# Kernel tuning notes

Measured on AMD Instinct MI355X. Metric: run time of the kernel, lower is better.

Reference implementation:

```python
"""One inference step (DEPTH layers) of a hybrid decoder trunk: Griffin-style parallel gated merge of
a causal multi-scale pooling mixer (PoolFormer) and a multi-scale retention mixer (RetNet), each
widened with a SiLU gate path, wrapped in sandwich RMSNorm and adaLN shift/scale/gate conditioning.

Inputs:
  x_prompt  (BATCH, SEQ, D_MODEL)           new sequences, positions 0..SEQ-1
  x_sample  (DEC_BATCH, DEC_SEQ, D_MODEL)   new tokens at positions PAST_LEN..PAST_LEN+DEC_SEQ-1
  state_pool (DEPTH, DEC_BATCH, POOL_BUF, D_POOL)       last 15 pooling-branch input rows
  state_ret  (DEPTH, DEC_BATCH, N_HEADS, HEAD_DK, HEAD_DV) retention recurrent state
  c_prompt (BATCH, D_MODEL), c_sample (DEC_BATCH, D_MODEL)  conditioning vectors
  weights (leading DEPTH axis)
Returns tuple:
  (y_prompt (BATCH, SEQ, D_MODEL),
   y_sample (DEC_BATCH, DEC_SEQ, D_MODEL),
   new_state_pool_prompt (DEPTH, BATCH, POOL_BUF, D_POOL),
   new_state_ret_prompt  (DEPTH, BATCH, N_HEADS, HEAD_DK, HEAD_DV),
   new_state_pool_sample (DEPTH, DEC_BATCH, POOL_BUF, D_POOL),
   new_state_ret_sample  (DEPTH, DEC_BATCH, N_HEADS, HEAD_DK, HEAD_DV))
"""
import jax, jax.numpy as jnp
from jax import lax

D_MODEL = 2048
BATCH = 4
SEQ = 2048
DEPTH = 1
DEC_BATCH = 128
DEC_SEQ = 1
PAST_LEN = 16384

D_POOL = D_MODEL // 2
POOL_WINDOWS = (2, 4, 8, 16)
POOL_GROUPS = len(POOL_WINDOWS)
POOL_GROUP_DIM = D_POOL // POOL_GROUPS
POOL_BUF = max(POOL_WINDOWS) - 1
N_HEADS = 8
HEAD_DK = D_MODEL // 16
HEAD_DV = D_MODEL // 8
D_QK = N_HEADS * HEAD_DK
D_V = N_HEADS * HEAD_DV
CHUNK = 128
ROPE_BASE = 10000.0
EPS = 1e-6
D_IN = 2 * D_POOL + 2 * D_QK + 2 * D_V
SPLITS = (D_POOL, 2 * D_POOL, 2 * D_POOL + D_QK, 2 * D_POOL + 2 * D_QK, 2 * D_POOL + 2 * D_QK + D_V)


def rmsnorm(x, g):
    xf = x.astype(jnp.float32)
    xf = xf * lax.rsqrt(jnp.mean(xf * xf, axis=-1, keepdims=True) + EPS)
    return xf * g.astype(jnp.float32)


def rotary(x, start):
    T = x.shape[1]
    half = HEAD_DK // 2
    inv = ROPE_BASE ** (-jnp.arange(half, dtype=jnp.float32) / half)
    pos = start + jnp.arange(T, dtype=jnp.float32)
    ang = pos[:, None] * inv[None, :]
    cos = jnp.cos(ang)[None, :, None, :]
    sin = jnp.sin(ang)[None, :, None, :]
    x1, x2 = x[..., :half], x[..., half:]
    return jnp.concatenate([x1 * cos - x2 * sin, x1 * sin + x2 * cos], axis=-1)


def pool_mixer(xa, buf, start, pool_w, pool_scale):
    B, T, _ = xa.shape
    P = POOL_BUF
    ext = jnp.concatenate([buf.astype(jnp.float32), xa.astype(jnp.float32)], axis=1)
    cs = jnp.concatenate([jnp.zeros((B, 1, D_POOL), jnp.float32), jnp.cumsum(ext, axis=1)], axis=1)
    pos = start + jnp.arange(T)
    outs = []
    for g, w in enumerate(POOL_WINDOWS):
        sl = slice(g * POOL_GROUP_DIM, (g + 1) * POOL_GROUP_DIM)
        win = cs[:, P + 1:P + 1 + T, sl] - cs[:, P + 1 - w:P + 1 - w + T, sl]
        cnt = jnp.minimum(pos + 1, w).astype(jnp.float32)[None, :, None]
        outs.append(win / cnt - ext[:, P:, sl])
    pooled = jnp.stack(outs, axis=2)
    mixed = jnp.einsum('btgc,gcd->btgd', pooled, pool_w).reshape(B, T, D_POOL) * pool_scale
    return mixed, ext[:, -POOL_BUF:]


def retention(q, k, v, S0):
    B, H, T, _ = q.shape
    C = min(CHUNK, T)
    NC = T // C
    lg = jnp.log1p(-jnp.power(2.0, -5.0 - jnp.arange(N_HEADS, dtype=jnp.float32)))
    idx = jnp.arange(C, dtype=jnp.float32)
    diff = idx[:, None] - idx[None, :]
    dmask = jnp.where(diff[None] >= 0, jnp.exp(jnp.maximum(diff, 0.0)[None] * lg[:, None, None]), 0.0)
    q_dec = jnp.exp((idx + 1.0)[None, :] * lg[:, None])[..., None]
    k_dec = jnp.exp((C - 1.0 - idx)[None, :] * lg[:, None])[..., None]
    chunk_dec = jnp.exp(C * lg)[:, None, None]

    def to_chunks(a):
        return jnp.moveaxis(a.reshape(B, H, NC, C, a.shape[-1]), 2, 0)

    def step(S, inp):
        qc, kc, vc = inp
        scores = jnp.einsum('bhld,bhmd->bhlm', qc, kc) * dmask
        o = jnp.einsum('bhlm,bhmv->bhlv', scores, vc) + jnp.einsum('bhld,bhdv->bhlv', qc * q_dec, S)
        S = chunk_dec * S + jnp.einsum('bhld,bhlv->bhdv', kc * k_dec, vc)
        return S, o

    S, o = lax.scan(step, S0, (to_chunks(q), to_chunks(k), to_chunks(v)))
    o = jnp.moveaxis(o, 0, 2).reshape(B, H, T, HEAD_DV)
    return o, S


def mixer_layer(x, c, buf, S0, start, ada_w, ada_b, g_pre, g_post, w_in, pool_w, pool_scale,
                gn_g, w_a_proj, w_b_proj, w_merge, b_merge, w_out):
    B, T, _ = x.shape
    mod = jax.nn.silu(c.astype(jnp.float32)) @ ada_w + ada_b
    shift, scale, gate = jnp.split(mod, 3, axis=-1)
    h = rmsnorm(x, g_pre) * (1.0 + scale[:, None]) + shift[:, None]
    z = h @ w_in
    a_x, a_g, q, k, v, b_g = jnp.split(z, SPLITS, axis=-1)
    y_a, new_buf = pool_mixer(a_x, buf, start, pool_w, pool_scale)
    y_a = y_a * jax.nn.silu(a_g)
    q = rotary(q.reshape(B, T, N_HEADS, HEAD_DK), start)
    k = rotary(k.reshape(B, T, N_HEADS, HEAD_DK), start) * (HEAD_DK ** -0.5)
    v = v.reshape(B, T, N_HEADS, HEAD_DV)
    o, S = retention(q.transpose(0, 2, 1, 3), k.transpose(0, 2, 1, 3), v.transpose(0, 2, 1, 3),
                     S0.astype(jnp.float32))
    o = o.transpose(0, 2, 1, 3)
    mu = jnp.mean(o, axis=-1, keepdims=True)
    var = jnp.mean(jnp.square(o - mu), axis=-1, keepdims=True)
    o = (o - mu) * lax.rsqrt(var + EPS) * gn_g
    y_b = o.reshape(B, T, D_V) * jax.nn.silu(b_g)
    ya = y_a @ w_a_proj
    yb = y_b @ w_b_proj
    gates = jax.nn.sigmoid(h @ w_merge + b_merge)
    g_a, g_b = jnp.split(gates, 2, axis=-1)
    out = rmsnorm((g_a * ya + g_b * yb) @ w_out, g_post)
    y = x.astype(jnp.float32) + gate[:, None] * out
    return y.astype(x.dtype), new_buf.astype(buf.dtype), S.astype(S0.dtype)


def setup_inputs(seed: int = 0) -> dict:
    key = jax.random.key(seed)
    ks = jax.random.split(key, 20)
    f32 = jnp.float32
    nrm = lambda k, shape, s: jax.random.normal(k, shape, f32) * s
    D = D_MODEL
    return {
        'x_prompt': nrm(ks[0], (BATCH, SEQ, D), 1.0),
        'x_sample': nrm(ks[1], (DEC_BATCH, DEC_SEQ, D), 1.0),
        'state_pool': nrm(ks[2], (DEPTH, DEC_BATCH, POOL_BUF, D_POOL), 1.0),
        'state_ret': nrm(ks[3], (DEPTH, DEC_BATCH, N_HEADS, HEAD_DK, HEAD_DV), 0.5),
        'c_prompt': nrm(ks[4], (BATCH, D), 1.0),
        'c_sample': nrm(ks[5], (DEC_BATCH, D), 1.0),
        'ada_w': nrm(ks[6], (DEPTH, D, 3 * D), 0.5 * D ** -0.5),
        'ada_b': nrm(ks[7], (DEPTH, 3 * D), 0.02),
        'g_pre': 1.0 + nrm(ks[8], (DEPTH, D), 0.02),
        'g_post': 1.0 + nrm(ks[9], (DEPTH, D), 0.02),
        'w_in': nrm(ks[10], (DEPTH, D, D_IN), D ** -0.5),
        'pool_w': nrm(ks[11], (DEPTH, POOL_GROUPS, POOL_GROUP_DIM, POOL_GROUP_DIM), POOL_GROUP_DIM ** -0.5),
        'pool_scale': 1.0 + nrm(ks[12], (DEPTH, D_POOL), 0.02),
        'gn_g': 1.0 + nrm(ks[13], (DEPTH, N_HEADS, HEAD_DV), 0.02),
        'w_a_proj': nrm(ks[14], (DEPTH, D_POOL, D), D_POOL ** -0.5),
        'w_b_proj': nrm(ks[15], (DEPTH, D_V, D), D_V ** -0.5),
        'w_merge': nrm(ks[16], (DEPTH, D, 2 * D), D ** -0.5),
        'b_merge': nrm(ks[17], (DEPTH, 2 * D), 0.02),
        'w_out': nrm(ks[18], (DEPTH, D, D), D ** -0.5),
    }


def reference(x_prompt, x_sample, state_pool, state_ret, c_prompt, c_sample, ada_w, ada_b, g_pre, g_post,
              w_in, pool_w, pool_scale, gn_g, w_a_proj, w_b_proj, w_merge, b_merge, w_out):
    xp, xs = x_prompt, x_sample
    pool_p, ret_p, pool_s, ret_s = [], [], [], []
    for l in range(DEPTH):
        params = (ada_w[l], ada_b[l], g_pre[l], g_post[l], w_in[l], pool_w[l], pool_scale[l], gn_g[l],
                  w_a_proj[l], w_b_proj[l], w_merge[l], b_merge[l], w_out[l])
        buf0 = jnp.zeros((xp.shape[0], POOL_BUF, D_POOL), state_pool.dtype)
        S00 = jnp.zeros((xp.shape[0], N_HEADS, HEAD_DK, HEAD_DV), state_ret.dtype)
        xp, bp, sp = mixer_layer(xp, c_prompt, buf0, S00, 0, *params)
        xs, bs, ss = mixer_layer(xs, c_sample, state_pool[l], state_ret[l], PAST_LEN, *params)
        pool_p.append(bp)
        ret_p.append(sp)
        pool_s.append(bs)
        ret_s.append(ss)
    new_pool_prompt = jnp.stack(pool_p, axis=0)
    new_ret_prompt = jnp.stack(ret_p, axis=0)
    new_pool_sample = jnp.stack(pool_s, axis=0)
    new_ret_sample = jnp.stack(ret_s, axis=0)
    return (xp, xs, new_pool_prompt, new_ret_prompt, new_pool_sample, new_ret_sample)
```

## Files before the change

### kernel.hip

```cpp
#include <hip/hip_runtime.h>
#include <cstdio>
#include <cstdint>

#ifndef PH_MASK
#define PH_MASK 255
#endif
#ifndef REP_PHASE
#define REP_PHASE -1
#define REP_N 1
#endif
#ifndef MK_N_LAUNCHES
#define MK_N_LAUNCHES 1
#endif

namespace pg8 {
#define PG8_LAS __attribute__((address_space(3)))
typedef unsigned short bf16_t;
typedef short bf16x8 __attribute__((ext_vector_type(8)));
typedef float f32x4 __attribute__((ext_vector_type(4)));
typedef unsigned u32x4 __attribute__((ext_vector_type(4)));
typedef unsigned u32x2 __attribute__((ext_vector_type(2)));
constexpr int BM = 256, BK = 64, HALF = 128, HTB = HALF * BK * 2  , STAGE_BYTES = 8 * HTB, NXCD = 8, WGM = 8;

__host__ __device__ __forceinline__ int lds_byte(int r, int c) { const int st = (r >> 4) * 2 + (c >> 5), rr = r & 15, cc = c & 31, ob = rr * 64 + cc * 2; return st * 1024 + (ob ^ (((ob >> 9) & 1) << 5)); }
// ... 380 lines not shown
        }
    }
    template <int NM> __device__ __forceinline__ void mid(pg8::f32x4 (&)[NM][2], int, int, int) const {}
};
struct EpiPool {
    static constexpr bool PERM = true; static constexpr int MID_T = 0;
    bf16* Y; const bf16* Z; const float* pscale;
    template <int NM> __device__ __forceinline__ void core(const pg8::f32x4 (&a)[NM][2], int row0, int cs, int fq) const {
        using namespace pg8;
        const int col = cs + 8 * fq;
        const f32x4 ps0 = *(const f32x4*)(pscale + col), ps1 = *(const f32x4*)(pscale + col + 4);
#pragma unroll
        for (int m = 0; m < NM; ++m) {
            const int row = row0 + m * 16;
            const u32x4 g = *(const u32x4*)(Z + (size_t)row * LDZ + ZC_AG + col);
            f32x4 v0 = a[m][0] * ps0, v1 = a[m][1] * ps1;
            v0[0] *= bf_lo(g.x); v0[1] *= bf_hi(g.x); v0[2] *= bf_lo(g.y); v0[3] *= bf_hi(g.y);
            v1[0] *= bf_lo(g.z); v1[1] *= bf_hi(g.z); v1[2] *= bf_lo(g.w); v1[3] *= bf_hi(g.w);
            u32x4 w; w.x = cvt_pk_bf16(v0[0], v0[1]); w.y = cvt_pk_bf16(v0[2], v0[3]); w.z = cvt_pk_bf16(v1[0], v1[1]); w.w = cvt_pk_bf16(v1[2], v1[3]);
            *(u32x4*)(Y + (size_t)row * LDY + col) = w;
        }
    }
    template <int NM> __device__ __forceinline__ void mid(pg8::f32x4 (&)[NM][2], int, int, int) const {}
};
struct EpiMerge {
    static constexpr bool PERM = true; static constexpr int MID_T = 16;
    bf16* O; const bf16* Z;
    template <int NM> __device__ __forceinline__ void mid(pg8::f32x4 (&a)[NM][2], int row0, int cs, int fq) const {
        using namespace pg8;
        const bf16* zb = Z + (size_t)row0 * LDZ + ZC_GA + cs + 8 * fq;
        asm volatile("" : "+v"(zb));
#pragma unroll
        for (int m = 0; m < NM; ++m) {
            const bf16* zr = zb + (size_t)(m * 16) * LDZ;
            const u32x4 ga = *(const u32x4*)zr, gb = *(const u32x4*)(zr + (ZC_GB - ZC_GA));
            f32x4& v0 = a[m][0]; f32x4& v1 = a[m][1];
            v0[0] *= bf_lo(ga.x) * __builtin_amdgcn_rcpf(bf_lo(gb.x)); v0[1] *= bf_hi(ga.x) * __builtin_amdgcn_rcpf(bf_hi(gb.x)); v0[2] *= bf_lo(ga.y) * __builtin_amdgcn_rcpf(bf_lo(gb.y)); v0[3] *= bf_hi(ga.y) * __builtin_amdgcn_rcpf(bf_hi(gb.y));
            v1[0] *= bf_lo(ga.z) * __builtin_amdgcn_rcpf(bf_lo(gb.z)); v1[1] *= bf_hi(ga.z) * __builtin_amdgcn_rcpf(bf_hi(gb.z)); v1[2] *= bf_lo(ga.w) * __builtin_amdgcn_rcpf(bf_lo(gb.w)); v1[3] *= bf_hi(ga.w) * __builtin_amdgcn_rcpf(bf_hi(gb.w));
            if (m & 1) asm volatile("" ::: "memory");
        }
    }
    template <int NM> __device__ __forceinline__ void core(const pg8::f32x4 (&a)[NM][2], int row0, int cs, int fq) const {
        using namespace pg8;
        const int col = cs + 8 * fq;
#pragma unroll
        for (int m = 0; m < NM; ++m) {
            const int row = row0 + m * 16;
            const u32x4 g = *(const u32x4*)(Z + (size_t)row * LDZ + ZC_GB + col);
            f32x4 v0 = a[m][0], v1 = a[m][1];
            v0[0] *= bf_lo(g.x); v0[1] *= bf_hi(g.x); v0[2] *= bf_lo(g.y); v0[3] *= bf_hi(g.y);
            v1[0] *= bf_lo(g.z); v1[1] *= bf_hi(g.z); v1[2] *= bf_lo(g.w); v1[3] *= bf_hi(g.w);
            u32x4 w; w.x = cvt_pk_bf16(v0[0], v0[1]); w.y = cvt_pk_bf16(v0[2], v0[3]); w.z = cvt_pk_bf16(v1[0], v1[1]); w.w = cvt_pk_bf16(v1[2], v1[3]);
            *(u32x4*)(O + (size_t)row * DM + col) = w;
        }
    }
};
struct EpiOut {
    static constexpr bool PERM = false; static constexpr int MID_T = 0;
    float* out; float* ss;
    template <int NM> __device__ __forceinline__ void core(const pg8::f32x4 (&a)[NM][2], int row0, int cs, int fq) const {
        using namespace pg8;
#pragma unroll
        for (int m = 0; m < NM; ++m) {
            const int row = row0 + m * 16;
            float s = 0.f;
#pragma unroll
            for (int n = 0; n < 2; ++n) { const f32x4 v = a[m][n]; s += (v[0] * v[0] + v[1] * v[1]) + (v[2] * v[2] + v[3] * v[3]); }
            s += __shfl_xor(s, 16); s += __shfl_xor(s, 32);
            if (fq == 0) ss[(size_t)row * 64 + (cs >> 5)] = s;
            if (row < MP + MS) {
                float* rowp = out + (row < MP ? O_YP + (size_t)row * DM : O_YS + (size_t)(row - MP) * DM) + cs + 4 * fq;
#pragma unroll
                for (int n = 0; n < 2; ++n) *(f32x4*)(rowp + n * 16) = a[m][n];
            }
        }
    }
    template <int NM> __device__ __forceinline__ void mid(pg8::f32x4 (&)[NM][2], int, int, int) const {}
};

__device__ __forceinline__ int rot_row(int n) { const int L = n & 127, hf = L >> 6, j = L & 63; return (n & ~127) + 32 * (j >> 4) + 8 * ((j >> 2) & 3) + 4 * hf + (j & 3); }
__device__ __forceinline__ void p0_transpose_item(const float* W, int N, bf16* WT, int ldw, int row_off, int koff, int rot_lo, int rot_hi, LAS float* scr, int item, int lane) {
    const int nblk = N / 32, kb = item / nblk, nb = item % nblk, k0 = 64 * kb, n0 = 32 * nb;
#pragma unroll 8
    for (int i = 0; i < 32; ++i) { const int kk = 2 * i + (lane >> 5); scr[kk * 33 + (lane & 31)] = W[(size_t)(k0 + kk) * N + n0 + (lane & 31)]; }
    LDS_WAIT(); asm volatile("" ::: "memory");
    const int c = lane & 7;
#pragma unroll
    for (int j = 0; j < 4; ++j) { const int n = (lane >> 3) + 8 * j; const LAS float* s = scr + (8 * c) * 33 + n;
        v4u o; o.x = pk2(s[0 * 33], s[1 * 33]); o.y = pk2(s[2 * 33], s[3 * 33]); o.z = pk2(s[4 * 33], s[5 * 33]); o.w = pk2(s[6 * 33], s[7 * 33]);
        int nn = n0 + n; if (nn >= rot_lo && nn < rot_hi) nn = rot_row(nn);
        *(GAS v4u*)(WT + (size_t)(row_off + nn) * ldw + koff + k0 + 8 * c) = o; }
    LDS_WAIT(); asm volatile("" ::: "memory");
}
__device__ __forceinline__ void p0_mod_item(Frame& F, int strip) {
    const int n0 = strip * 32, lane = F.lane, fr = lane & 15, fq = lane >> 4, wave = F.wave;
    f32x4 acc[9][2];
#pragma unroll
    for (int a = 0; a < 9; ++a) { acc[a][0] = (f32x4){0.f, 0.f, 0.f, 0.f}; acc[a][1] = (f32x4){0.f, 0.f, 0.f, 0.f}; }
    for (int ks = 0; ks < 8; ++ks) {
        const int k0 = wave * 256 + ks * 32 + 8 * fq;
        bf16x8 bfr[2];
#pragma unroll
        for (int nt = 0; nt < 2; ++nt) {
            float w[8];
#pragma unroll
            for (int j = 0; j < 8; ++j) w[j] = F.ada_w[(size_t)(k0 + j) * 6144 + n0 + 16 * nt + fr];
            v4u p; p.x = pk2(w[0], w[1]); p.y = pk2(w[2], w[3]); p.z = pk2(w[4], w[5]); p.w = pk2(w[6], w[7]);
            bfr[nt] = __builtin_bit_cast(bf16x8, p);
        }
#pragma unroll
        for (int mt = 0; mt < 9; ++mt) {
            const int row = 16 * mt + fr;
            f32x4 a0 = (f32x4){0.f, 0.f, 0.f, 0.f}, a1 = a0;
            if (row < 132) { const float* cp = (row < 4 ? F.c_p + (size_t)row * DM : F.c_s + (size_t)(row - 4) * DM) + k0; a0 = *(const f32x4*)cp; a1 = *(const f32x4*)(cp + 4); }
            v4u p; p.x = pk2(silu_(a0[0]), silu_(a0[1])); p.y = pk2(silu_(a0[2]), silu_(a0[3])); p.z = pk2(silu_(a1[0]), silu_(a1[1])); p.w = pk2(silu_(a1[2]), silu_(a1[3]));
            const bf16x8 afr = __builtin_bit_cast(bf16x8, p);
            acc[mt][0] = __builtin_amdgcn_mfma_f32_16x16x32_bf16(afr, bfr[0], acc[mt][0], 0, 0, 0);
            acc[mt][1] = __builtin_amdgcn_mfma_f32_16x16x32_bf16(afr, bfr[1], acc[mt][1], 0, 0, 0);
        }
    }
    LAS float* red = (LAS float*)F.lds;
    for (int w = 0; w < 8; ++w) {
        if (wave == w) {
#pragma unroll
            for (int mt = 0; mt < 9; ++mt)
#pragma unroll
                for (int nt = 0; nt < 2; ++nt)
#pragma unroll
                    for (int r = 0; r < 4; ++r) { const int idx = (16 * mt + 4 * fq + r) * 32 + 16 * nt + fr; if (w == 0) red[idx] = acc[mt][nt][r]; else red[idx] += acc[mt][nt][r]; }
        }
        __syncthreads();
    }
    for (int i = F.tid; i < 132 * 32; i += NWAVES * 64) { const int r = i >> 5, cc = i & 31; F.mod[(size_t)r * 6144 + n0 + cc] = red[i] + F.ada_b[n0 + cc]; }
    __syncthreads();
}
__device__ __forceinline__ void rope_entry(int prow, int i, float* cosT, float* sinT) {
    double th = 1.0, bs = 0.8659643233600653;
    for (int e = i; e; e >>= 1) { if (e & 1) th *= bs; bs *= bs; }
    const double t2 = th * th; double c = 1.0, s = th, tc = 1.0, ts = th;
#pragma unroll 1
    for (int n = 1; n <= 12; ++n) { tc *= -t2 / (double)((2 * n - 1) * (2 * n)); c += tc; ts *= -t2 / (double)((2 * n) * (2 * n + 1)); s += ts; }
    const int pos = prow < SEQ ? prow : PAST;
    double rc = 1.0, rs = 0.0, bc = c, bn = s;
    for (int e = pos; e; e >>= 1) { if (e & 1) { const double t = rc * bc - rs * bn; rs = rc * bn + rs * bc; rc = t; } const double t = bc * bc - bn * bn; bn = 2.0 * bc * bn; bc = t; }
    cosT[prow * 64 + i] = (float)rc; sinT[prow * 64 + i] = (float)rs;
}
__device__ __forceinline__ void p0_prologue(Frame& F) {
    if (F.vcu < 192) for (int s = F.vcu; s < 192; s += F.G) p0_mod_item(F, s);
    LAS float* scr = (LAS float*)(F.lds + RING_OFF + F.wave * 16384);
    const int gw = F.vcu * NWAVES + F.wave, NGW = F.G * NWAVES;
    constexpr int I_IN = 32 * 256, I_MG = 32 * 128, I_A = 16 * 64, I_B = 32 * 64, I_O = 32 * 64, I_P = 4 * 8;
    constexpr int NITEMS = I_IN + I_MG + I_A + I_B + I_O + 4 * I_P;
    for (int it = gw; it < NITEMS; it += NGW) {
        int r = it;
        if (r < I_IN) { p0_transpose_item(F.w_in, DIN, F.Wcat, DM, 0, 0, ZC_Q, ZC_V, scr, r, F.lane); continue; } r -= I_IN;
        if (r < I_MG) { p0_transpose_item(F.w_merge, 4096, F.Wcat, DM, DIN, 0, 0, 0, scr, r, F.lane); continue; } r -= I_MG;
        if (r < I_A) { p0_transpose_item(F.w_a, DM, F.Wab, LDY, 0, 0, 0, 0, scr, r, F.lane); continue; } r -= I_A;
        if (r < I_B) { p0_transpose_item(F.w_b, DM, F.Wab, LDY, 0, 1024, 0, 0, scr, r, F.lane); continue; } r -= I_B;
        if (r < I_O) { p0_transpose_item(F.w_out, DM, F.Wout, DM, 0, 0, 0, 0, scr, r, F.lane); continue; } r -= I_O;
        { const int g = r / I_P; p0_transpose_item(F.pool_w + (size_t)g * 65536, 256, F.PoolW, 256, g * 256, 0, 0, 0, scr, r % I_P, F.lane); }
    }
    const int gt = F.vcu * (NWAVES * 64) + F.tid, NGT = F.G * NWAVES * 64;
    for (int e = gt; e < 2049 * 64; e += NGT) rope_entry(e >> 6, e & 63, F.ropec, F.ropes);
}

__device__ __forceinline__ void h_row(Frame& F, const float* xrow, const float* modrow, bf16* orow) {
    const GAS f32x4* xr = (const GAS f32x4*)xrow + F.lane;
    f32x4 v[8]; float s = 0.f;
#pragma unroll
    for (int j = 0; j < 8; ++j) { v[j] = xr[64 * j]; s += (v[j].x * v[j].x + v[j].y * v[j].y) + (v[j].z * v[j].z + v[j].w * v[j].w); }
    const float rstd = 1.0f / sqrtf(wave_sum(s) * (1.0f / DM) + EPS);
    GAS v2u* o8 = (GAS v2u*)orow + F.lane;
#pragma unroll
    for (int j = 0; j < 8; ++j) {
        const int col = 4 * F.lane + 256 * j;
        const f32x4 g = *(const f32x4*)(F.g_pre + col), sh = *(const f32x4*)(modrow + col), sc = *(const f32x4*)(modrow + DM + col);
        const f32x4 o = v[j] * rstd * g * (sc + 1.0f) + sh;
        v2u w; w.x = pk2(o.x, o.y); w.y = pk2(o.z, o.w); o8[64 * j] = w;
    }
}

__device__ __forceinline__ unsigned off_a(unsigned row, unsigned ch) { return 2048u * (row >> 3) + 512u * (ch >> 2) + 64u * (row & 7) + 16u * ((ch & 3) ^ ((row >> 2) & 3)); }
struct RowA { unsigned e, d; };
struct TrA { unsigned t0, t1; };
__device__ __forceinline__ RowA row_addr(unsigned lane) { RowA r; r.e = off_a(lane & 31, lane >> 5); r.d = off_a(lane & 31, 2 + (lane >> 5)) - r.e; return r; }
__device__ __forceinline__ TrA tr_addr(unsigned lane) { const unsigned h = lane >> 5, blk = (lane >> 4) & 1, q = (lane & 15) >> 2, p = lane & 3; TrA t;
    t.t0 = off_a(8 * h + q, 2 * blk + (p >> 1)) + 8 * (p & 1); t.t1 = off_a(8 * h + 4 + q, 2 * blk + (p >> 1)) + 8 * (p & 1); return t; }
__device__ __forceinline__ bf16x8 frag_row(const LAS unsigned char* img, const RowA& ra, int s) { return *(const LAS bf16x8*)(img + (ra.e + (unsigned)(s & 1) * ra.d + 512u * (unsigned)(s >> 1))); }
__device__ __forceinline__ bf16x8 frag_tr(const LAS unsigned char* img, const TrA& ta, int c, int ks) {
    const s16x4 lo = __builtin_bit_cast(s16x4, __builtin_amdgcn_ds_read_tr16_b64_v4i16((LAS s16x4*)(img + ta.t0 + 512 * c + 4096 * ks)));
    const s16x4 hi = __builtin_bit_cast(s16x4, __builtin_amdgcn_ds_read_tr16_b64_v4i16((LAS s16x4*)(img + ta.t1 + 512 * c + 4096 * ks)));
    return __builtin_shufflevector(lo, hi, 0, 1, 2, 3, 4, 5, 6, 7);
}
#define MFMA32(a, b, c) __builtin_amdgcn_mfma_f32_32x32x16_bf16((a), (b), (c), 0, 0, 0)
__device__ __forceinline__ int crow(int reg, int h) { return (reg & 3) + 8 * (reg >> 2) + 4 * h; }

__device__ __forceinline__ void ret_ab_unit(Frame& F, int unit) {
    const int bh = unit >> 3, dh = (unit >> 2) & 1, dq = unit & 3, b = bh >> 3, h = bh & 7, lane = fresh_lane(), wave = F.wave, hh = lane >> 5, tid_ = wave * 64 + lane;
    const float lg = lg2gamma(h);
    const float cdec = __builtin_amdgcn_exp2f(128.0f * lg);
    const int di = wave & 1, dj = (wave >> 1) & 1;
    const TrA ta = tr_addr(lane);
    f32x16 acc;
#pragma unroll
    for (int e = 0; e < 16; ++e) acc[e] = 0.f;
    const bf16* Zb = F.Z + (size_t)(b * SEQ) * LDZ;
    v4u r0[4], r1[4];
#define AB_LOAD(c, R) do { _Pragma("unroll") for (int i = 0; i < 2; ++i) { const int n = tid_ + 512 * i, row = n >> 3, ch = n & 7; const bf16* rp = Zb + (size_t)((c) * 128 + row) * LDZ; \
        R[i] = *(const GAS v4u*)(rp + ZC_K + h * DK + dh * 64 + ch * 8); R[2 + i] = *(const GAS v4u*)(rp + ZC_V + h * DV + dq * 64 + ch * 8); } } while (0)
#define AB_STORE(buf, R) do { _Pragma("unroll") for (int i = 0; i < 2; ++i) { const int n = tid_ + 512 * i, row = n >> 3, ch = n & 7; \
        const float d = __builtin_amdgcn_exp2f((float)(127 - row) * lg); v4u kk = R[i]; \
        kk.x = pk2(bflo(kk.x) * d, bfhi(kk.x) * d); kk.y = pk2(bflo(kk.y) * d, bfhi(kk.y) * d); kk.z = pk2(bflo(kk.z) * d, bfhi(kk.z) * d); kk.w = pk2(bflo(kk.w) * d, bfhi(kk.w) * d); \
        const unsigned o = (unsigned)(buf) * 65536u + (unsigned)(row >> 5) * 8192u + off_a(row & 31, ch); \
        *(LAS v4u*)(F.lds + o) = kk; *(LAS v4u*)(F.lds + 32768u + o) = R[2 + i]; } } while (0)
#define AB_STEP(c, RC, RN) do { \
        if ((c) + 2 < 16) AB_LOAD((c) + 2, RC); \
        if (wave < 4) { \
            if ((c) > 0) { v4u w0, w1; w0.x = pk2(acc[0], acc[1]); w0.y = pk2(acc[2], acc[3]); w0.z = pk2(acc[4], acc[5]); w0.w = pk2(acc[6], acc[7]); \
                w1.x = pk2(acc[8], acc[9]); w1.y = pk2(acc[10], acc[11]); w1.z = pk2(acc[12], acc[13]); w1.w = pk2(acc[14], acc[15]); \
                bf16* sn = F.SN + ((((size_t)(bh * 16 + (c)) * 32 + (2 * dh + di) * 8 + (2 * dq + dj)) * 64 + lane) * 16); \
                *(GAS v4u*)sn = w0; *(GAS v4u*)(sn + 8) = w1; } \
            _Pragma("unroll") for (int e = 0; e < 16; ++e) acc[e] *= cdec; \
            const LAS unsigned char* kb = F.lds + ((c) & 1) * 65536; const LAS unsigned char* vb = kb + 32768; \
            _Pragma("unroll") for (int kk = 0; kk < 8; ++kk) acc = MFMA32(frag_tr(kb + (kk >> 1) * 8192, ta, di, kk & 1), frag_tr(vb + (kk >> 1) * 8192, ta, dj, kk & 1), acc); \
        } \
        if ((c) + 1 < 16) AB_STORE(((c) + 1) & 1, RN); \
        __syncthreads(); } while (0)
    AB_LOAD(0, r0); AB_LOAD(1, r1); AB_STORE(0, r0); __syncthreads();
#pragma unroll 1
    for (int c = 0; c < 16; c += 2) { AB_STEP(c, r0, r1); AB_STEP(c + 1, r1, r0); }
#undef AB_LOAD
#undef AB_STORE
#undef AB_STEP
    if (wave < 4) {
        float* so = F.out + O_RP + (size_t)bh * (DK * DV);
        const int dv = 64 * dq + 32 * dj + (lane & 31);
#pragma unroll
        for (int e = 0; e < 16; ++e) so[(size_t)(64 * dh + 32 * di + crow(e, hh)) * DV + dv] = acc[e];
    }
}

__device__ __forceinline__ void pooled_prompt(Frame& F) {
    const int gt = F.vcu * (NWAVES * 64) + F.tid, NGT = F.G * NWAVES * 64;
    for (int it = gt; it < MP * 128; it += NGT) {
        const int row = it >> 7, q = it & 127, t = row & (SEQ - 1), w = 2 << (q >> 5), cnt = (t + 1 < w) ? t + 1 : w;
        const bf16* p = F.Z + (size_t)row * LDZ + ZC_AX + q * 8;
        v4u x[16];
#pragma unroll
        for (int j = 0; j < 16; ++j) x[j] = (j < cnt) ? *(const GAS v4u*)(p - (size_t)j * LDZ) : (v4u){0u, 0u, 0u, 0u};
        float s[8] = {0.f, 0.f, 0.f, 0.f, 0.f, 0.f, 0.f, 0.f};
#pragma unroll
        for (int j = 0; j < 16; ++j) { s[0] += bflo(x[j].x); s[1] += bfhi(x[j].x); s[2] += bflo(x[j].y); s[3] += bfhi(x[j].y); s[4] += bflo(x[j].z); s[5] += bfhi(x[j].z); s[6] += bflo(x[j].w); s[7] += bfhi(x[j].w); }
        const float inv = 1.0f / (float)cnt;
        const float a[8] = {bflo(x[0].x), bfhi(x[0].x), bflo(x[0].y), bfhi(x[0].y), bflo(x[0].z), bfhi(x[0].z), bflo(x[0].w), bfhi(x[0].w)};
        v4u o; o.x = pk2(s[0] * inv - a[0], s[1] * inv - a[1]); o.y = pk2(s[2] * inv - a[2], s[3] * inv - a[3]); o.z = pk2(s[4] * inv - a[4], s[5] * inv - a[5]); o.w = pk2(s[6] * inv - a[6], s[7] * inv - a[7]);
        *(GAS v4u*)(F.POOLED + (size_t)row * DPOOL + q * 8) = o;
    }
}
__device__ __forceinline__ void pooled_sample(Frame& F) {
    const int gt = F.vcu * (NWAVES * 64) + F.tid, NGT = F.G * NWAVES * 64;
    for (int it = gt; it < MS * 128; it += NGT) {
        const int bs = it >> 7, q = it & 127, w = 2 << (q >> 5);
        const v4u x = *(const GAS v4u*)(F.Z + (size_t)(MP + bs) * LDZ + ZC_AX + q * 8);
        float a[8] = {bflo(x.x), bfhi(x.x), bflo(x.y), bfhi(x.y), bflo(x.z), bfhi(x.z), bflo(x.w), bfhi(x.w)}, s[8];
#pragma unroll
        for (int e = 0; e < 8; ++e) s[e] = a[e];
        const float* sp = F.st_pool + (size_t)bs * 15 * DPOOL + q * 8;
        float* op = F.out + O_PS + (size_t)bs * 15 * DPOOL + q * 8;
#pragma unroll
        for (int i = 14; i >= 0; --i) {
            const f32x4 b0 = *(const f32x4*)(sp + (size_t)i * DPOOL), b1 = *(const f32x4*)(sp + (size_t)i * DPOOL + 4);
            if (i >= 1) { *(f32x4*)(op + (size_t)(i - 1) * DPOOL) = b0; *(f32x4*)(op + (size_t)(i - 1) * DPOOL + 4) = b1; }
            if (15 - i < w) { s[0] += b0.x; s[1] += b0.y; s[2] += b0.z; s[3] += b0.w; s[4] += b1.x; s[5] += b1.y; s[6] += b1.z; s[7] += b1.w; }
        }
        const float inv = 1.0f / (float)w;
        v4u o; o.x = pk2(s[0] * inv - a[0], s[1] * inv - a[1]); o.y = pk2(s[2] * inv - a[2], s[3] * inv - a[3]); o.z = pk2(s[4] * inv - a[4], s[5] * inv - a[5]); o.w = pk2(s[6] * inv - a[6], s[7] * inv - a[7]);
        *(GAS v4u*)(F.POOLED + (size_t)(MP + bs) * DPOOL + q * 8) = o;
    }
}
__device__ __forceinline__ void ret_sample_item(Frame& F, int item) {
    const int bs = item >> 3, h = item & 7, lane = F.lane, wave = F.wave, row = MP + bs;
    const float gam = 1.0f - __builtin_amdgcn_exp2f((float)(-5 - h));
    const bf16* zr = F.Z + (size_t)row * LDZ;
    f32x4 v4; { const v2u x = *(const GAS v2u*)(zr + ZC_V + h * DV + 4 * lane); v4 = (f32x4){bflo(x.x), bfhi(x.x), bflo(x.y), bfhi(x.y)}; }
    const float* s0 = F.st_ret + ((size_t)(bs * NH + h) * DK) * DV + 4 * lane;
    float* s1 = F.out + O_RS + ((size_t)(bs * NH + h) * DK) * DV + 4 * lane;
    f32x4 o4 = (f32x4){0.f, 0.f, 0.f, 0.f};
    f32x4 sv[16];
#pragma unroll
    for (int r = 0; r < 16; ++r) sv[r] = *(const f32x4*)(s0 + (size_t)(16 * wave + r) * DV);
#pragma unroll
    for (int r = 0; r < 16; ++r) {
        const int dk = 16 * wave + r;
        const float qd = bf1(zr[ZC_Q + h * DK + dk]), kd = bf1(zr[ZC_K + h * DK + dk]);
        const f32x4 sn = sv[r] * gam + v4 * kd;
        *(f32x4*)(s1 + (size_t)dk * DV) = sn;
        o4 += sn * qd;
    }
    LAS float* part = (LAS float*)(F.lds);
    *(LAS f32x4*)(part + wave * 256 + 4 * lane) = o4;
    __syncthreads();
    if (wave == 0) {
        f32x4 o = *(LAS f32x4*)(part + 4 * lane);
#pragma unroll
        for (int w = 1; w < 8; ++w) o += *(LAS f32x4*)(part + w * 256 + 4 * lane);
        const float mu = wave_sum((o.x + o.y) + (o.z + o.w)) * (1.0f / DV);
        o = o - mu;
        const float var = wave_sum((o.x * o.x + o.y * o.y) + (o.z * o.z + o.w * o.w)) * (1.0f / DV);
        const float rstd = 1.0f / sqrtf(var + EPS);
        const f32x4 g = *(const f32x4*)(F.gn_g + h * DV + 4 * lane);
        const v2u x = *(const GAS v2u*)(zr + ZC_BG + h * DV + 4 * lane);
        o = o * rstd * g; o.x *= bflo(x.x); o.y *= bfhi(x.x); o.z *= bflo(x.y); o.w *= bfhi(x.y);
        v2u wv; wv.x = pk2(o.x, o.y); wv.y = pk2(o.z, o.w);
        *(GAS v2u*)(F.YAB + (size_t)row * LDY + 1024 + h * DV + 4 * lane) = wv;
    }
    __syncthreads();
}

__device__ __forceinline__ void ret_c_unit(Frame& F, int unit) {
    const int bh = unit >> 4, c = unit & 15, b = bh >> 3, h = bh & 7, lane = fresh_lane(), wave = F.wave, hh = lane >> 5, l31 = lane & 31, tid_ = wave * 64 + lane;
    const float lg = lg2gamma(h);
    const int ti = wave & 3, wh = wave >> 2;
    const RowA ra = row_addr(lane); const TrA ta = tr_addr(lane);
    const int rowbase = b * SEQ + c * 128;
    const bf16* Zb = F.Z + (size_t)rowbase * LDZ;
    LAS unsigned char* Qi = F.lds; LAS unsigned char* Ki = F.lds + 32768; LAS unsigned char* Vi = F.lds + 65536;
    {
        v4u rq[4], rk[4], rv[8];
#pragma unroll
        for (int i = 0; i < 4; ++i) { const int n = tid_ + 512 * i, row = n >> 4, ch = n & 15; const bf16* rp = Zb + (size_t)row * LDZ;
            rq[i] = *(const GAS v4u*)(rp + ZC_Q + h * DK + ch * 8); rk[i] = *(const GAS v4u*)(rp + ZC_K + h * DK + ch * 8); }
#pragma unroll
        for (int i = 0; i < 8; ++i) { const int n = tid_ + 512 * i, row = n >> 5, ch = n & 31; rv[i] = *(const GAS v4u*)(Zb + (size_t)row * LDZ + ZC_V + h * DV + ch * 8); }
#pragma unroll
        for (int i = 0; i < 4; ++i) { const int n = tid_ + 512 * i, row = n >> 4, ch = n & 15; const unsigned o = (unsigned)(row >> 5) * 8192u + off_a(row & 31, ch);
            *(LAS v4u*)(Qi + o) = rq[i]; *(LAS v4u*)(Ki + o) = rk[i]; }
#pragma unroll
        for (int i = 0; i < 8; ++i) { const int n = tid_ + 512 * i, row = n >> 5, ch = n & 31;
            *(LAS v4u*)(Vi + (unsigned)((row >> 5) * 2 + (ch >> 4)) * 8192u + off_a(row & 31, ch & 15)) = rv[i]; }
    }
    const bf16* snb = F.SN + (((size_t)(bh * 16 + c) * 32) * 64 + lane) * 16;
    v4u sf[2][2][4];
    if (c > 0) {
#pragma unroll
        for (int i = 0; i < 2; ++i)
#pragma unroll
            for (int s2 = 0; s2 < 2; ++s2)
#pragma unroll
                for (int j = 0; j < 4; ++j) sf[i][s2][j] = *(const GAS v4u*)(snb + (size_t)(i * 8 + 4 * wh + j) * 1024 + 8 * s2);
    }
    __syncthreads();
    f32x16 X[2];
#pragma unroll
    for (int t = 0; t < 2; ++t) {
        const int sj = 2 * wh + t;
#pragma unroll
        for (int e = 0; e < 16; ++e) X[t][e] = 0.f;
        if (sj <= ti) {
#pragma unroll
            for (int ks = 0; ks < 8; ++ks) X[t] = MFMA32(frag_row(Ki + sj * 8192, ra, ks), frag_row(Qi + ti * 8192, ra, ks), X[t]);
        }
    }
    __syncthreads();
#pragma unroll
    for (int t = 0; t < 2; ++t) {
        const int sj = 2 * wh + t;
        if (sj <= ti) {
            const int tt = 32 * ti + l31;
#pragma unroll
            for (int g = 0; g < 4; ++g) {
                float p[4];
#pragma unroll
                for (int e = 0; e < 4; ++e) { const int s = 32 * sj + 8 * g + 4 * hh + e; const float f = __builtin_amdgcn_exp2f(-(float)(s + 1) * lg); p[e] = (s <= tt) ? X[t][4 * g + e] * f : 0.f; }
                v2u w; w.x = pk2(p[0], p[1]); w.y = pk2(p[2], p[3]);
                *(LAS v2u*)(Ki + ti * 8192 + off_a(l31, 4 * sj + g) + 8 * hh) = w;
            }
        }
    }
    f32x16 O[4];
// ... 1 lines not shown
    for (int j = 0; j < 4; ++j)
#pragma unroll
        for (int e = 0; e < 16; ++e) O[j][e] = 0.f;
    const unsigned qb = 2048u * (l31 >> 3) + 64u * (l31 & 7) + 8u * hh, qm = (l31 >> 2) & 3;
    const LAS unsigned char* Qt = Qi + ti * 8192 + qb;
#define QFRAG(i, s2) __builtin_shufflevector(*(const LAS s16x4*)(Qt + 512 * (i) + 16 * ((2 * (s2)) ^ qm)), *(const LAS s16x4*)(Qt + 512 * (i) + 16 * ((2 * (s2) + 1) ^ qm)), 0, 1, 2, 3, 4, 5, 6, 7)
    if (c > 0) {
#pragma unroll
        for (int i = 0; i < 2; ++i)
#pragma unroll
            for (int s2 = 0; s2 < 2; ++s2) { const bf16x8 a = QFRAG(i, s2);
#pragma unroll
                for (int j = 0; j < 4; ++j) O[j] = MFMA32(a, __builtin_bit_cast(bf16x8, sf[i][s2][j]), O[j]); }
#pragma unroll
        for (int i = 0; i < 2; ++i)
#pragma unroll
            for (int s2 = 0; s2 < 2; ++s2)
#pragma unroll
                for (int j = 0; j < 4; ++j) sf[i][s2][j] = *(const GAS v4u*)(snb + (size_t)((i + 2) * 8 + 4 * wh + j) * 1024 + 8 * s2);
    }
    __syncthreads();
    for (int kk = 0; kk < 2 * (ti + 1); ++kk) {
        const bf16x8 a = frag_row(Ki + ti * 8192, ra, kk);
        const LAS unsigned char* vimg = Vi + ((kk >> 1) * 2 + wh) * 8192;
#pragma unroll
        for (int j = 0; j < 4; ++j) O[j] = MFMA32(a, frag_tr(vimg, ta, j, kk & 1), O[j]);
    }
    if (c > 0) {
#pragma unroll
        for (int i = 0; i < 2; ++i)
#pragma unroll
            for (int s2 = 0; s2 < 2; ++s2) { const bf16x8 a = QFRAG(i + 2, s2);
#pragma unroll
                for (int j = 0; j < 4; ++j) O[j] = MFMA32(a, __builtin_bit_cast(bf16x8, sf[i][s2][j]), O[j]); }
    }
#undef QFRAG
    LAS float* st = (LAS float*)(F.lds + STAT_OFF);
    float mu[16], rs[16];
#pragma unroll
    for (int e = 0; e < 16; ++e) {
        const float f = __builtin_amdgcn_exp2f((float)(crow(e, hh) + 32 * ti + 1) * lg);
        float s = 0.f;
#pragma unroll
        for (int j = 0; j < 4; ++j) { O[j][e] *= f; s += O[j][e]; }
        s += __shfl_xor(s, 1); s += __shfl_xor(s, 2); s += __shfl_xor(s, 4); s += __shfl_xor(s, 8); s += __shfl_xor(s, 16);
        if (l31 == 0) st[(32 * ti + crow(e, hh)) * 2 + wh] = s;
    }
    __syncthreads();
#pragma unroll
    for (int e = 0; e < 16; ++e) { const int r = 32 * ti + crow(e, hh); mu[e] = (st[r * 2] + st[r * 2 + 1]) * (1.0f / DV); }
#pragma unroll
    for (int e = 0; e < 16; ++e) {
        float s = 0.f;
#pragma unroll
        for (int j = 0; j < 4; ++j) { O[j][e] -= mu[e]; s += O[j][e] * O[j][e]; }
        s += __shfl_xor(s, 1); s += __shfl_xor(s, 2); s += __shfl_xor(s, 4); s += __shfl_xor(s, 8); s += __shfl_xor(s, 16);
        if (l31 == 0) st[256 + (32 * ti + crow(e, hh)) * 2 + wh] = s;
    }
    __syncthreads();
#pragma unroll
    for (int e = 0; e < 16; ++e) { const int r = 32 * ti + crow(e, hh); rs[e] = 1.0f / sqrtf((st[256 + r * 2] + st[256 + r * 2 + 1]) * (1.0f / DV) + EPS); }
    LAS float* T = (LAS float*)F.lds;
#pragma unroll
    for (int j = 0; j < 4; ++j) {
        const float g = F.gn_g[h * DV + 128 * wh + 32 * j + l31];
#pragma unroll
        for (int e = 0; e < 16; ++e) T[(32 * ti + crow(e, hh)) * 256 + 128 * wh + 32 * j + l31] = O[j][e] * rs[e] * g;
    }
    __syncthreads();
    {
        v4u bg[8];
#pragma unroll
        for (int i = 0; i < 8; ++i) { const int n = tid_ + 512 * i, row = n >> 5, ch = n & 31; bg[i] = *(const GAS v4u*)(Zb + (size_t)row * LDZ + ZC_BG + h * DV + ch * 8); }
#pragma unroll
        for (int i = 0; i < 8; ++i) { const int n = tid_ + 512 * i, row = n >> 5, ch = n & 31;
            const f32x4 t0 = *(const LAS f32x4*)(T + row * 256 + ch * 8), t1 = *(const LAS f32x4*)(T + row * 256 + ch * 8 + 4);
            v4u o; o.x = pk2(t0.x * bflo(bg[i].x), t0.y * bfhi(bg[i].x)); o.y = pk2(t0.z * bflo(bg[i].y), t0.w * bfhi(bg[i].y));
            o.z = pk2(t1.x * bflo(bg[i].z), t1.y * bfhi(bg[i].z)); o.w = pk2(t1.z * bflo(bg[i].w), t1.w * bfhi(bg[i].w));
            *(GAS v4u*)(F.YAB + (size_t)(rowbase + row) * LDY + 1024 + h * DV + ch * 8) = o; }
    }
    __syncthreads();
}

__device__ __forceinline__ void final_row(Frame& F, const float* xrow, float* yrow, const float* ssrow, const float* gaterow) {
    const float s = ssrow[F.lane];
    const float rstd = 1.0f / sqrtf(wave_sum(s) * (1.0f / DM) + EPS);
#pragma unroll
    for (int j = 0; j < 8; ++j) {
        const int col = 4 * F.lane + 256 * j;
        const f32x4 x = *(const f32x4*)(xrow + col), o = *(const f32x4*)(yrow + col), g = *(const f32x4*)(F.g_post + col), gt = *(const f32x4*)(gaterow + col);
        *(f32x4*)(yrow + col) = x + gt * (o * rstd * g);
    }
}

struct Args { const float* in[19]; float* out; unsigned char* ws; int ph_lo, ph_hi; };
constexpr int N_PHASES = 8;
__global__ void __launch_bounds__(NWAVES * 64, 2) hybrid_fwd(Args args) {
    extern __shared__ __attribute__((aligned(16))) unsigned char lds[];
    Frame F;
    F.lds = (LAS unsigned char*)lds;
    F.MISC = (volatile LAS unsigned*)(F.lds + MISC_OFF);
    F.wave = __builtin_amdgcn_readfirstlane((int)threadIdx.x >> 6); F.lane = fresh_lane(); F.tid = F.wave * 64 + F.lane;
    F.G = gridDim.x; { const int bx = blockIdx.x; F.vcu = (F.G % 8 == 0) ? (bx % 8) * (F.G / 8) + bx / 8 : bx; }
    unsigned char* ws = args.ws;
    F.ctl = (gu32*)(ws + WS_CTL);
    F.x_p = args.in[0]; F.x_s = args.in[1]; F.st_pool = args.in[2]; F.st_ret = args.in[3]; F.c_p = args.in[4]; F.c_s = args.in[5]; F.ada_w = args.in[6]; F.ada_b = args.in[7];
    F.g_pre = args.in[8]; F.g_post = args.in[9]; F.w_in = args.in[10]; F.pool_w = args.in[11]; F.pool_scale = args.in[12]; F.gn_g = args.in[13]; F.w_a = args.in[14]; F.w_b = args.in[15];
    F.w_merge = args.in[16]; F.b_merge = args.in[17]; F.w_out = args.in[18]; F.out = args.out;
    F.ropec = (float*)(ws + WS_ROPE); F.ropes = F.ropec + 2049 * 64; F.mod = (float*)(ws + WS_MOD); F.ss = (float*)(ws + WS_SS);
    F.Wcat = (bf16*)(ws + WS_WCAT); F.Wab = (bf16*)(ws + WS_WAB); F.Wout = (bf16*)(ws + WS_WOUT); F.PoolW = (bf16*)(ws + WS_POOLW);
    F.H = (bf16*)(ws + WS_H); F.Z = (bf16*)(ws + WS_Z); F.YAB = (bf16*)(ws + WS_YAB); F.POOLED = (bf16*)(ws + WS_POOLED); F.SN = (bf16*)(ws + WS_SN); F.MB = (bf16*)(ws + WS_MB);
    for (int u = F.tid; u < (LDS_BYTES - LDSCTL_OFF) / 4; u += NWAVES * 64) ((LAS unsigned*)(F.lds + LDSCTL_OFF))[u] = 0u;
    __syncthreads();
    const int lo = args.ph_lo, hi = args.ph_hi;
    XcdBarrier bar; bar.bar = (unsigned*)(F.ctl + CW_BAR); bar.x = 0; bar.st = nullptr; bar.wave = F.wave;
    if (hi - lo > 1) bar = xcd_barrier_post((unsigned*)(F.ctl + CW_BAR), F.MISC + 8, F.wave);
#define IN(k) (lo <= (k) && (k) < hi)
#define PHASE_BEGIN() do { F.lane = fresh_lane(); F.tid = F.wave * 64 + F.lane; } while (0)
#define SEAM(k) do { if (IN(k) && IN((k) + 1)) xcd_barrier(bar); } while (0)
    const int gw = F.vcu * NWAVES + F.wave, NGW = F.G * NWAVES;

    if (((PH_MASK >> 0) & 1) && IN(0)) for (int rep_ = 0; rep_ < (REP_PHASE == 0 ? REP_N : 1); ++rep_) { PHASE_BEGIN(); p0_prologue(F); } SEAM(0);

    if (((PH_MASK >> 1) & 1) && IN(1)) for (int rep_ = 0; rep_ < (REP_PHASE == 1 ? REP_N : 1); ++rep_) { PHASE_BEGIN();
        for (int m = gw; m < MP + MS; m += NGW) {
            const float* xr = m < MP ? F.x_p + (size_t)m * DM : F.x_s + (size_t)(m - MP) * DM;
            const float* mr = F.mod + (size_t)(m < MP ? (m >> 11) : 4 + (m - MP)) * 6144;
            h_row(F, xr, mr, F.H + (size_t)m * DM);
        }
    } SEAM(1);

    if (((PH_MASK >> 2) & 1) && IN(2)) for (int rep_ = 0; rep_ < (REP_PHASE == 2 ? REP_N : 1); ++rep_) { PHASE_BEGIN();
        pg8::Gemm g{F.H, F.Wcat, DM, DM, DM, 0}; pg8::StaticOrder S; S.init(MP, LDZ, F.G, (int)blockIdx.x);
        EpiZ E{F.Z, F.b_merge, F.ropec, F.ropes, F.out + O_PP, F.out + O_PS};
        pg8::gemm_phase<EpiZ, pg8::StaticOrder, true, true>(F.lds + RING_OFF, g, S, E, F.tid);
        PHASE_BEGIN();
        { pg8::Gemm gs{F.H + (size_t)MP * DM, F.Wcat, DM, DM, DM, 0}; pg8::sgemm_phase<EpiZ>(F.lds + RING_OFF, gs, MP, LDZ / 64, F.vcu, F.G, E, F.tid); }
    } SEAM(2);

    if (((PH_MASK >> 3) & 1) && IN(3)) for (int rep_ = 0; rep_ < (REP_PHASE == 3 ? REP_N : 1); ++rep_) { PHASE_BEGIN();
        for (int u = F.vcu; u < 256; u += F.G) ret_ab_unit(F, u);
        PHASE_BEGIN();
        pooled_prompt(F);
        pooled_sample(F);
        PHASE_BEGIN();
        for (int it = F.vcu; it < MS * NH; it += F.G) ret_sample_item(F, it);
    } SEAM(3);

    if (((PH_MASK >> 4) & 1) && IN(4)) for (int rep_ = 0; rep_ < (REP_PHASE == 4 ? REP_N : 1); ++rep_) { PHASE_BEGIN();
        for (int u = F.vcu; u < 512; u += F.G) ret_c_unit(F, u);
        PHASE_BEGIN();
        pg8::Gemm g{F.POOLED, F.PoolW, 256, DPOOL, 256, 512}; pg8::StaticOrder S; S.init(MT, DPOOL, F.G, (int)blockIdx.x);
        EpiPool E{F.YAB, F.Z, F.pool_scale};
        pg8::gemm_phase<EpiPool, pg8::StaticOrder, true, true>(F.lds + RING_OFF, g, S, E, F.tid);
    } SEAM(4);

    if (((PH_MASK >> 5) & 1) && IN(5)) for (int rep_ = 0; rep_ < (REP_PHASE == 5 ? REP_N : 1); ++rep_) { PHASE_BEGIN();
        pg8::Gemm g{F.YAB, F.Wab, LDY, LDY, LDY, 0}; pg8::StaticOrder S; S.init(MP, DM, F.G, (int)blockIdx.x);
        EpiMerge E{F.MB, F.Z};
        pg8::gemm_phase<EpiMerge, pg8::StaticOrder, true, true>(F.lds + RING_OFF, g, S, E, F.tid);
        PHASE_BEGIN();
        { pg8::Gemm gs{F.YAB + (size_t)MP * LDY, F.Wab, LDY, LDY, LDY, 0}; pg8::sgemm_phase<EpiMerge>(F.lds + RING_OFF, gs, MP, DM / 64, F.vcu, F.G, E, F.tid); }
    } SEAM(5);

    if (((PH_MASK >> 6) & 1) && IN(6)) for (int rep_ = 0; rep_ < (REP_PHASE == 6 ? REP_N : 1); ++rep_) { PHASE_BEGIN();
        pg8::Gemm g{F.MB, F.Wout, DM, DM, DM, 0}; pg8::StaticOrder S; S.init(MP, DM, F.G, (int)blockIdx.x);
        EpiOut E{F.out, F.ss};
        pg8::gemm_phase<EpiOut, pg8::StaticOrder, true, true>(F.lds + RING_OFF, g, S, E, F.tid);
        PHASE_BEGIN();
        { pg8::Gemm gs{F.MB + (size_t)MP * DM, F.Wout, DM, DM, DM, 0}; pg8::sgemm_phase<EpiOut>(F.lds + RING_OFF, gs, MP, DM / 64, F.vcu, F.G, E, F.tid); }
    } SEAM(6);

    if (((PH_MASK >> 7) & 1) && IN(7)) for (int rep_ = 0; rep_ < (REP_PHASE == 7 ? REP_N : 1); ++rep_) { PHASE_BEGIN();
        for (int m = gw; m < MP + MS; m += NGW) {
            const float* xr = m < MP ? F.x_p + (size_t)m * DM : F.x_s + (size_t)(m - MP) * DM;
            float* yr = F.out + (m < MP ? O_YP + (size_t)m * DM : O_YS + (size_t)(m - MP) * DM);
            const float* gr = F.mod + (size_t)(m < MP ? (m >> 11) : 4 + (m - MP)) * 6144 + 2 * DM;
            final_row(F, xr, yr, F.ss + (size_t)m * 64, gr);
        }
    }
#undef IN
#undef SEAM
}

extern "C" void kernel_launch(void* const* d_in, const int* in_sizes, int n_in, void* d_out, int out_size, void* d_ws, size_t ws_size, hipStream_t stream) {
    static int grid = 0;
    if (grid == 0) {
        if (n_in != 19 || ws_size < WS_END) { fprintf(stderr, "kernel_launch: unexpected inputs (n_in %d, ws %zu)\n", n_in, ws_size); grid = -1; return; }
        int dev = 0, cus = 0, per_cu = 0;
        if (hipGetDevice(&dev) != hipSuccess || hipDeviceGetAttribute(&cus, hipDeviceAttributeMultiprocessorCount, dev) != hipSuccess) { grid = -1; return; }
        if (hipFuncSetAttribute((const void*)hybrid_fwd, hipFuncAttributeMaxDynamicSharedMemorySize, LDS_BYTES) != hipSuccess) { fprintf(stderr, "kernel_launch: hipFuncSetAttribute failed\n"); grid = -1; return; }
        if (hipOccupancyMaxActiveBlocksPerMultiprocessor(&per_cu, (const void*)hybrid_fwd, NWAVES * 64, LDS_BYTES) != hipSuccess || per_cu < 1) { fprintf(stderr, "kernel_launch: occupancy query says %d\n", per_cu); per_cu = 1; }
        (void)hipGetLastError();
        grid = cus;
    }
    if (grid < 0) return;
    (void)hipMemsetAsync((char*)d_ws + WS_CTL, 0, CTL_ZERO_BYTES, stream);
    Args a{};
    for (int i = 0; i < 19; ++i) a.in[i] = (const float*)d_in[i];
    a.out = (float*)d_out; a.ws = (unsigned char*)d_ws;
    if (MK_N_LAUNCHES == 1) { a.ph_lo = 0; a.ph_hi = N_PHASES; hipLaunchKernelGGL(hybrid_fwd, dim3(grid), dim3(NWAVES * 64), LDS_BYTES, stream, a); }
    else for (int p = 0; p < N_PHASES; ++p) { a.ph_lo = p; a.ph_hi = p + 1; hipLaunchKernelGGL(hybrid_fwd, dim3(grid), dim3(NWAVES * 64), LDS_BYTES, stream, a); }
}
```

Before: 902.4 us.

## Add nontemporal loads/stores, chunk pooling work, and ticket-schedule retention units after pool GEMM

Several unrelated changes. Streaming weight, state and final-row accesses now use nontemporal loads and stores to reduce cache pollution. The pooling phase is split into 512-item chunks assigned per workgroup instead of a grid-strided loop. In phase 4 the pool GEMM runs first, and the retention chunk units follow on a dynamic atomic-ticket queue for load balancing. The ticket queue adds two syncthreads and one atomic per unit, and it depends on the control counters being reset between launches.

```diff
diff --git a/kernel.hip b/kernel.hip
--- a/kernel.hip
+++ b/kernel.hip
@@ -486,7 +486,7 @@
 __device__ __forceinline__ void p0_transpose_item(const float* W, int N, bf16* WT, int ldw, int row_off, int koff, int rot_lo, int rot_hi, LAS float* scr, int item, int lane) {
     const int nblk = N / 32, kb = item / nblk, nb = item % nblk, k0 = 64 * kb, n0 = 32 * nb;
 #pragma unroll 8
-    for (int i = 0; i < 32; ++i) { const int kk = 2 * i + (lane >> 5); scr[kk * 33 + (lane & 31)] = W[(size_t)(k0 + kk) * N + n0 + (lane & 31)]; }
+    for (int i = 0; i < 32; ++i) { const int kk = 2 * i + (lane >> 5); scr[kk * 33 + (lane & 31)] = __builtin_nontemporal_load(W + (size_t)(k0 + kk) * N + n0 + (lane & 31)); }
     LDS_WAIT(); asm volatile("" ::: "memory");
     const int c = lane & 7;
 #pragma unroll
@@ -508,7 +508,7 @@
         for (int nt = 0; nt < 2; ++nt) {
             float w[8];
 #pragma unroll
-            for (int j = 0; j < 8; ++j) w[j] = F.ada_w[(size_t)(k0 + j) * 6144 + n0 + 16 * nt + fr];
+            for (int j = 0; j < 8; ++j) w[j] = __builtin_nontemporal_load(F.ada_w + (size_t)(k0 + j) * 6144 + n0 + 16 * nt + fr);
             v4u p; p.x = pk2(w[0], w[1]); p.y = pk2(w[2], w[3]); p.z = pk2(w[4], w[5]); p.w = pk2(w[6], w[7]);
             bfr[nt] = __builtin_bit_cast(bf16x8, p);
         }
@@ -644,9 +644,8 @@
     }
 }
 
-__device__ __forceinline__ void pooled_prompt(Frame& F) {
-    const int gt = F.vcu * (NWAVES * 64) + F.tid, NGT = F.G * NWAVES * 64;
-    for (int it = gt; it < MP * 128; it += NGT) {
+__device__ __forceinline__ void pooled_prompt(Frame& F, int it0, int it1) {
+    for (int it = it0 + F.tid; it < it1; it += NWAVES * 64) {
         const int row = it >> 7, q = it & 127, t = row & (SEQ - 1), w = 2 << (q >> 5), cnt = (t + 1 < w) ? t + 1 : w;
         const bf16* p = F.Z + (size_t)row * LDZ + ZC_AX + q * 8;
         v4u x[16];
@@ -661,9 +660,8 @@
         *(GAS v4u*)(F.POOLED + (size_t)row * DPOOL + q * 8) = o;
     }
 }
-__device__ __forceinline__ void pooled_sample(Frame& F) {
-    const int gt = F.vcu * (NWAVES * 64) + F.tid, NGT = F.G * NWAVES * 64;
-    for (int it = gt; it < MS * 128; it += NGT) {
+__device__ __forceinline__ void pooled_sample(Frame& F, int it0, int it1) {
+    for (int it = it0 + F.tid; it < it1; it += NWAVES * 64) {
         const int bs = it >> 7, q = it & 127, w = 2 << (q >> 5);
         const v4u x = *(const GAS v4u*)(F.Z + (size_t)(MP + bs) * LDZ + ZC_AX + q * 8);
         float a[8] = {bflo(x.x), bfhi(x.x), bflo(x.y), bfhi(x.y), bflo(x.z), bfhi(x.z), bflo(x.w), bfhi(x.w)}, s[8];
@@ -692,13 +690,13 @@
     f32x4 o4 = (f32x4){0.f, 0.f, 0.f, 0.f};
     f32x4 sv[16];
 #pragma unroll
-    for (int r = 0; r < 16; ++r) sv[r] = *(const f32x4*)(s0 + (size_t)(16 * wave + r) * DV);
+    for (int r = 0; r < 16; ++r) sv[r] = __builtin_nontemporal_load((const f32x4*)(s0 + (size_t)(16 * wave + r) * DV));
 #pragma unroll
     for (int r = 0; r < 16; ++r) {
         const int dk = 16 * wave + r;
         const float qd = bf1(zr[ZC_Q + h * DK + dk]), kd = bf1(zr[ZC_K + h * DK + dk]);
         const f32x4 sn = sv[r] * gam + v4 * kd;
-        *(f32x4*)(s1 + (size_t)dk * DV) = sn;
+        __builtin_nontemporal_store(sn, (f32x4*)(s1 + (size_t)dk * DV));
         o4 += sn * qd;
     }
     LAS float* part = (LAS float*)(F.lds);
@@ -866,14 +864,23 @@
     __syncthreads();
 }
 
+
+constexpr int CW_Q = 8192;
+__device__ __forceinline__ int wg_ticket(Frame& F, int q, int n) {
+    __syncthreads();
+    if (F.tid == 0) F.MISC[16] = __hip_atomic_fetch_add((unsigned*)(F.ctl + CW_Q + 64 * q), (unsigned)n, __ATOMIC_RELAXED, __HIP_MEMORY_SCOPE_AGENT);
+    __syncthreads();
+    return (int)F.MISC[16];
+}
+
 __device__ __forceinline__ void final_row(Frame& F, const float* xrow, float* yrow, const float* ssrow, const float* gaterow) {
     const float s = ssrow[F.lane];
     const float rstd = 1.0f / sqrtf(wave_sum(s) * (1.0f / DM) + EPS);
 #pragma unroll
     for (int j = 0; j < 8; ++j) {
         const int col = 4 * F.lane + 256 * j;
-        const f32x4 x = *(const f32x4*)(xrow + col), o = *(const f32x4*)(yrow + col), g = *(const f32x4*)(F.g_post + col), gt = *(const f32x4*)(gaterow + col);
-        *(f32x4*)(yrow + col) = x + gt * (o * rstd * g);
+        const f32x4 x = __builtin_nontemporal_load((const f32x4*)(xrow + col)), o = __builtin_nontemporal_load((const f32x4*)(yrow + col)), g = *(const f32x4*)(F.g_post + col), gt = *(const f32x4*)(gaterow + col);
+        __builtin_nontemporal_store(x + gt * (o * rstd * g), (f32x4*)(yrow + col));
     }
 }
 
@@ -925,18 +932,17 @@
     if (((PH_MASK >> 3) & 1) && IN(3)) for (int rep_ = 0; rep_ < (REP_PHASE == 3 ? REP_N : 1); ++rep_) { PHASE_BEGIN();
         for (int u = F.vcu; u < 256; u += F.G) ret_ab_unit(F, u);
         PHASE_BEGIN();
-        pooled_prompt(F);
-        pooled_sample(F);
+        { const int gw512 = F.vcu; for (int k = gw512; k < 2048 + 32; k += F.G) { if (k < 2048) pooled_prompt(F, k * 512, k * 512 + 512); else pooled_sample(F, (k - 2048) * 512, (k - 2048) * 512 + 512); } }
         PHASE_BEGIN();
         for (int it = F.vcu; it < MS * NH; it += F.G) ret_sample_item(F, it);
     } SEAM(3);
 
     if (((PH_MASK >> 4) & 1) && IN(4)) for (int rep_ = 0; rep_ < (REP_PHASE == 4 ? REP_N : 1); ++rep_) { PHASE_BEGIN();
-        for (int u = F.vcu; u < 512; u += F.G) ret_c_unit(F, u);
+        { pg8::Gemm g{F.POOLED, F.PoolW, 256, DPOOL, 256, 512}; pg8::StaticOrder S; S.init(MT, DPOOL, F.G, (int)blockIdx.x);
+          EpiPool E{F.YAB, F.Z, F.pool_scale};
+          pg8::gemm_phase<EpiPool, pg8::StaticOrder, true, true>(F.lds + RING_OFF, g, S, E, F.tid); }
         PHASE_BEGIN();
-        pg8::Gemm g{F.POOLED, F.PoolW, 256, DPOOL, 256, 512}; pg8::StaticOrder S; S.init(MT, DPOOL, F.G, (int)blockIdx.x);
-        EpiPool E{F.YAB, F.Z, F.pool_scale};
-        pg8::gemm_phase<EpiPool, pg8::StaticOrder, true, true>(F.lds + RING_OFF, g, S, E, F.tid);
+        for (;;) { const int t = wg_ticket(F, 4 * rep_ + 3, 1); if (t >= 512) break; ret_c_unit(F, t); }
     } SEAM(4);
 
     if (((PH_MASK >> 5) & 1) && IN(5)) for (int rep_ = 0; rep_ < (REP_PHASE == 5 ? REP_N : 1); ++rep_) { PHASE_BEGIN();
```

Measured after the change: 894.0 us. Within noise of the previous version (-0.9%).
